# Kernel tuning notes

Hardware: AMD Instinct MI355X
Metric: run time of the kernel (lower is better)

Reference implementation:

```python
import math
import jax, jax.numpy as jnp
from jax import lax
import numpy as np

D_MODEL = 2048
BATCH = 4
SEQ = 2048
DEPTH = 4
DEC_BATCH = 2
DEC_SEQ = 16384

GRID_W = 64
NA_HEADS = 16
NA_HEAD_DIM = 64
NA_WIDTH = NA_HEADS * NA_HEAD_DIM
NA_KH_MAX = 8
NA_KW = 16
LRU_WIDTH = 512
LRU_BLOCKS = 8
LRU_BLOCK_DIM = LRU_WIDTH // LRU_BLOCKS
LRU_CONV = 4
LRU_C = 8.0
S5_WIDTH = 512
S5_GROUP = 16
S5_GROUPS = S5_WIDTH // S5_GROUP
S5_STATE = 64
MIX_WIDTH = NA_WIDTH + LRU_WIDTH + S5_WIDTH
IN_WIDTH = 3 * NA_WIDTH + 2 * LRU_WIDTH + S5_WIDTH
D_FF = 4 * D_MODEL
EPS = 1e-6


def _rmsnorm(x, g):
    xf = x.astype(jnp.float32)
    y = xf * lax.rsqrt(jnp.mean(xf * xf, axis=-1, keepdims=True) + EPS)
    return (y * g.astype(jnp.float32)).astype(x.dtype)


def _neighbourhood_attention(q, k, v, rpb):
    b, t, _ = q.shape
    rows = t // GRID_W
    kh = min(NA_KH_MAX, rows)
    shp = (b, rows, GRID_W, NA_HEADS, NA_HEAD_DIM)
    q = q.reshape(shp) * (NA_HEAD_DIM ** -0.5)
    k = k.reshape(shp)
    v = v.reshape(shp)
    cols = np.arange(GRID_W)
    col_start = np.clip(cols - NA_KW // 2, 0, GRID_W - NA_KW)
    col_idx = col_start[:, None] + np.arange(NA_KW)[None, :]
    dc_idx = col_idx - cols[:, None] + (NA_KW - 1)
    bias_cols = rpb[:, :, dc_idx]

    def row_block(r):
        rs = jnp.clip(r - kh // 2, 0, rows - kh)
        k_rows = lax.dynamic_slice_in_dim(k, rs, kh, axis=1)
        v_rows = lax.dynamic_slice_in_dim(v, rs, kh, axis=1)
        k_win = k_rows[:, :, col_idx]
        v_win = v_rows[:, :, col_idx]
        q_r = lax.dynamic_index_in_dim(q, r, axis=1, keepdims=False)
        s = jnp.einsum('bwhd,bawkhd->bwhak', q_r, k_win).astype(jnp.float32)
        dr = rs + jnp.arange(kh) - r + (NA_KH_MAX - 1)
        bias = jnp.take(bias_cols, dr, axis=1)
        s = s + jnp.transpose(bias, (2, 0, 1, 3)).astype(jnp.float32)[None]
        p = jax.nn.softmax(s.reshape(b, GRID_W, NA_HEADS, kh * NA_KW), axis=-1)
        p = p.reshape(b, GRID_W, NA_HEADS, kh, NA_KW).astype(v.dtype)
        return jnp.einsum('bwhak,bawkhd->bwhd', p, v_win)

    out = lax.map(row_block, jnp.arange(rows))
    return jnp.transpose(out, (1, 0, 2, 3, 4)).reshape(b, t, NA_WIDTH)


def _linear_scan(a, u, reverse):
    def combine(e1, e2):
        a1, b1 = e1
        a2, b2 = e2
        return a1 * a2, a2 * b1 + b2
    return lax.associative_scan(combine, (a, u), reverse=reverse, axis=1)[1]


def _rglru_direction(xc, w_a, b_a, w_x, b_x, lam, reverse):
    bsz, t, _ = xc.shape
    xb = xc.reshape(bsz, t, LRU_BLOCKS, LRU_BLOCK_DIM)
    r = jax.nn.sigmoid(jnp.einsum('btnj,njk->btnk', xb, w_a).reshape(bsz, t, LRU_WIDTH) + b_a)
    i = jax.nn.sigmoid(jnp.einsum('btnj,njk->btnk', xb, w_x).reshape(bsz, t, LRU_WIDTH) + b_x)
    log_a = LRU_C * r.astype(jnp.float32) * jax.nn.log_sigmoid(lam.astype(jnp.float32))
    a = jnp.exp(log_a)
    mult = jnp.sqrt(-jnp.expm1(2.0 * log_a))
    u = mult * (i * xc).astype(jnp.float32)
    return _linear_scan(a, u, reverse)


def _rglru_branch(xr, gate, conv_w, conv_b, w_a, b_a, w_x, b_x, lam):
    t = xr.shape[1]
    left = LRU_CONV // 2
    xp = jnp.pad(xr, ((0, 0), (left, LRU_CONV - 1 - left), (0, 0)))
    xc = sum(xp[:, j:j + t] * conv_w[j] for j in range(LRU_CONV)) + conv_b
    h = (_rglru_direction(xc, w_a[0], b_a[0], w_x[0], b_x[0], lam[0], False)
         + _rglru_direction(xc, w_a[1], b_a[1], w_x[1], b_x[1], lam[1], True))
    return h.astype(xr.dtype) * jax.nn.gelu(gate)


def _s5_direction(u, a_re, a_im, log_dt, b_re, b_im, c_re, c_im, reverse):
    f32 = jnp.float32
    a_re = a_re.astype(f32)
    a_im = a_im.astype(f32)
    b_re = b_re.astype(f32)
    b_im = b_im.astype(f32)
    dt = jnp.exp(log_dt.astype(f32))[:, None]
    mag = jnp.exp(a_re * dt)
    lb_re = mag * jnp.cos(a_im * dt)
    lb_im = mag * jnp.sin(a_im * dt)
    den = a_re * a_re + a_im * a_im
    n_re = lb_re - 1.0
    n_im = lb_im
    co_re = (n_re * a_re + n_im * a_im) / den
    co_im = (n_im * a_re - n_re * a_im) / den
    bb_re = co_re[..., None] * b_re - co_im[..., None] * b_im
    bb_im = co_re[..., None] * b_im + co_im[..., None] * b_re
    in_re = jnp.einsum('btgh,gph->btgp', u, bb_re)
    in_im = jnp.einsum('btgh,gph->btgp', u, bb_im)
    ar = jnp.broadcast_to(lb_re, in_re.shape)
    ai = jnp.broadcast_to(lb_im, in_re.shape)

    def combine(e1, e2):
        ar1, ai1, br1, bi1 = e1
        ar2, ai2, br2, bi2 = e2
        return (ar1 * ar2 - ai1 * ai2, ar1 * ai2 + ai1 * ar2,
                ar2 * br1 - ai2 * bi1 + br2, ar2 * bi1 + ai2 * br1 + bi2)

    _, _, s_re, s_im = lax.associative_scan(combine, (ar, ai, in_re, in_im), reverse=reverse, axis=1)
    return (jnp.einsum('btgp,ghp->btgh', s_re, c_re.astype(f32))
            - jnp.einsum('btgp,ghp->btgh', s_im, c_im.astype(f32)))


def _s5_branch(xs, a_re, a_im, log_dt, b_re, b_im, c_re, c_im, d, w_glu, b_glu):
    bsz, t, _ = xs.shape
    xf = xs.astype(jnp.float32)
    u = xf.reshape(bsz, t, S5_GROUPS, S5_GROUP)
    y = (_s5_direction(u, a_re[0], a_im[0], log_dt[0], b_re[0], b_im[0], c_re[0], c_im[0], False)
         + _s5_direction(u, a_re[1], a_im[1], log_dt[1], b_re[1], b_im[1], c_re[1], c_im[1], True))
    y = y.reshape(bsz, t, S5_WIDTH) + d.astype(jnp.float32) * xf
    y = jax.nn.gelu(y).astype(xs.dtype)
    return y * jax.nn.sigmoid(y @ w_glu + b_glu)


def _mixer(h, w_in, na_rpb, lru_conv_w, lru_conv_b, lru_w_a, lru_b_a, lru_w_x, lru_b_x, lru_lambda,
           s5_a_re, s5_a_im, s5_log_dt, s5_b_re, s5_b_im, s5_c_re, s5_c_im, s5_d, s5_w_glu, s5_b_glu,
           g_out, w_out):
    z = h @ w_in
    q, k, v, xr, gate, xs = jnp.split(
        z, [NA_WIDTH, 2 * NA_WIDTH, 3 * NA_WIDTH, 3 * NA_WIDTH + LRU_WIDTH, 3 * NA_WIDTH + 2 * LRU_WIDTH], axis=-1)
    ya = _neighbourhood_attention(q, k, v, na_rpb)
    yb = _rglru_branch(xr, gate, lru_conv_w, lru_conv_b, lru_w_a, lru_b_a, lru_w_x, lru_b_x, lru_lambda)
    yc = _s5_branch(xs, s5_a_re, s5_a_im, s5_log_dt, s5_b_re, s5_b_im, s5_c_re, s5_c_im, s5_d, s5_w_glu, s5_b_glu)
    ga, gb, gc = jnp.split(g_out, [NA_WIDTH, NA_WIDTH + LRU_WIDTH])
    y = jnp.concatenate([_rmsnorm(ya, ga), _rmsnorm(yb, gb), _rmsnorm(yc, gc)], axis=-1)
    return y @ w_out


def _trunk(x, norm_mix_g, w_in, na_rpb, lru_conv_w, lru_conv_b, lru_w_a, lru_b_a, lru_w_x, lru_b_x,
           lru_lambda, s5_a_re, s5_a_im, s5_log_dt, s5_b_re, s5_b_im, s5_c_re, s5_c_im, s5_d, s5_w_glu,
           s5_b_glu, g_out, w_out, norm_mlp_g, w_mlp_up, w_mlp_down, final_g):
    for l in range(DEPTH):
        h = _rmsnorm(x, norm_mix_g[l])
        x = x + _mixer(h, w_in[l], na_rpb[l], lru_conv_w[l], lru_conv_b[l], lru_w_a[l], lru_b_a[l],
                       lru_w_x[l], lru_b_x[l], lru_lambda[l], s5_a_re[l], s5_a_im[l], s5_log_dt[l],
                       s5_b_re[l], s5_b_im[l], s5_c_re[l], s5_c_im[l], s5_d[l], s5_w_glu[l], s5_b_glu[l],
                       g_out[l], w_out[l])
        h = _rmsnorm(x, norm_mlp_g[l])
        x = x + jnp.square(jax.nn.relu(h @ w_mlp_up[l])) @ w_mlp_down[l]
    return _rmsnorm(x, final_g)


def setup_inputs(seed: int = 0) -> dict:
    key = jax.random.key(seed)
    ks = jax.random.split(key, 32)
    f32 = jnp.float32
    L = DEPTH

    def nrm(k, shape, scale):
        return jax.random.normal(k, shape, f32) * scale

    x_prompt = nrm(ks[0], (BATCH, SEQ, D_MODEL), 1.0)
    x_sample = nrm(ks[1], (DEC_BATCH, DEC_SEQ, D_MODEL), 1.0)
    norm_mix_g = 1.0 + nrm(ks[2], (L, D_MODEL), 0.02)
    w_in = nrm(ks[3], (L, D_MODEL, IN_WIDTH), D_MODEL ** -0.5)
    na_rpb = nrm(ks[4], (L, NA_HEADS, 2 * NA_KH_MAX - 1, 2 * NA_KW - 1), 0.1)
    lru_conv_w = nrm(ks[5], (L, LRU_CONV, LRU_WIDTH), LRU_CONV ** -0.5)
    lru_conv_b = nrm(ks[6], (L, LRU_WIDTH), 0.01)
    lru_w_a = nrm(ks[7], (L, 2, LRU_BLOCKS, LRU_BLOCK_DIM, LRU_BLOCK_DIM), LRU_BLOCK_DIM ** -0.5)
    lru_b_a = nrm(ks[8], (L, 2, LRU_WIDTH), 0.01)
    lru_w_x = nrm(ks[9], (L, 2, LRU_BLOCKS, LRU_BLOCK_DIM, LRU_BLOCK_DIM), LRU_BLOCK_DIM ** -0.5)
    lru_b_x = nrm(ks[10], (L, 2, LRU_WIDTH), 0.01)
    a_pow = jax.random.uniform(ks[11], (L, 2, LRU_WIDTH), f32, 0.9, 0.999)
    s_l = a_pow ** (1.0 / LRU_C)
    lru_lambda = jnp.log(s_l) - jnp.log1p(-s_l)
    n_idx = jnp.arange(S5_STATE, dtype=f32)
    s5_a_re = -0.5 + nrm(ks[12], (L, 2, S5_GROUPS, S5_STATE), 0.01)
    s5_a_im = math.pi * n_idx + nrm(ks[13], (L, 2, S5_GROUPS, S5_STATE), 0.01)
    s5_log_dt = jax.random.uniform(ks[14], (L, 2, S5_GROUPS), f32, math.log(1e-3), math.log(1e-1))
    s5_b_re = nrm(ks[15], (L, 2, S5_GROUPS, S5_STATE, S5_GROUP), (2 * S5_GROUP) ** -0.5)
    s5_b_im = nrm(ks[16], (L, 2, S5_GROUPS, S5_STATE, S5_GROUP), (2 * S5_GROUP) ** -0.5)
    s5_c_re = nrm(ks[17], (L, 2, S5_GROUPS, S5_GROUP, S5_STATE), (2 * S5_STATE) ** -0.5)
    s5_c_im = nrm(ks[18], (L, 2, S5_GROUPS, S5_GROUP, S5_STATE), (2 * S5_STATE) ** -0.5)
    s5_d = nrm(ks[19], (L, S5_WIDTH), 1.0)
    s5_w_glu = nrm(ks[20], (L, S5_WIDTH, S5_WIDTH), S5_WIDTH ** -0.5)
    s5_b_glu = nrm(ks[21], (L, S5_WIDTH), 0.01)
    g_out = 1.0 + nrm(ks[22], (L, MIX_WIDTH), 0.02)
    w_out = nrm(ks[23], (L, MIX_WIDTH, D_MODEL), MIX_WIDTH ** -0.5)
    norm_mlp_g = 1.0 + nrm(ks[24], (L, D_MODEL), 0.02)
    w_mlp_up = nrm(ks[25], (L, D_MODEL, D_FF), D_MODEL ** -0.5)
    w_mlp_down = nrm(ks[26], (L, D_FF, D_MODEL), D_FF ** -0.5)
    final_g = 1.0 + nrm(ks[27], (D_MODEL,), 0.02)
    return {'x_prompt': x_prompt, 'x_sample': x_sample, 'norm_mix_g': norm_mix_g, 'w_in': w_in,
            'na_rpb': na_rpb, 'lru_conv_w': lru_conv_w, 'lru_conv_b': lru_conv_b, 'lru_w_a': lru_w_a,
            'lru_b_a': lru_b_a, 'lru_w_x': lru_w_x, 'lru_b_x': lru_b_x, 'lru_lambda': lru_lambda,
# ... rest of the reference not shown
```

## Files before the change

kernel.hip:

```cpp
#include <hip/hip_runtime.h>
#include <cstdio>
#include <cstdint>
namespace pg8 {
#define PG8_LAS __attribute__((address_space(3)))
typedef unsigned short bf16_t;
typedef short bf16x8 __attribute__((ext_vector_type(8)));
typedef float f32x4 __attribute__((ext_vector_type(4)));
typedef unsigned u32x4 __attribute__((ext_vector_type(4)));
constexpr int BM = 256, BK = 64, HALF = 128, HTB = HALF * BK * 2  , STAGE_BYTES = 8 * HTB, NXCD = 8, WGM = 8;

__host__ __device__ __forceinline__ int lds_byte(int r, int c) { const int st = (r >> 4) * 2 + (c >> 5), rr = r & 15, cc = c & 31, ob = rr * 64 + cc * 2; return st * 1024 + (ob ^ (((ob >> 9) & 1) << 5)); }
__host__ __device__ __forceinline__ void stage_rc(int b, int& R, int& C) { const int st = b / 1024, sb = b % 1024, swz = sb ^ (((sb >> 9) & 1) << 5); R = (st >> 1) * 16 + swz / 64; C = (st & 1) * 32 + (swz % 64) / 2; }
__host__ __device__ __forceinline__ int perm32(int rho) { const int n = rho >> 4, i = rho & 15; return 8 * (i >> 2) + 4 * n + (i & 3); }

struct Unit { int pm, pn; };
struct Gemm { const bf16_t* A; const bf16_t* Bt; int M, N, K; };

struct StaticOrder {
    int nM, nN, nwg, G, c;
    __host__ __device__ void init(int M, int N, int G_, int c_) { nM = M / BM; nN = N / BM; nwg = nM * nN; G = G_; c = c_; }
    __host__ __device__ bool next(int i, Unit& u) const {
        const long L = (long)i * G + c; if (L >= nwg) return false;
        int wgid = (int)L; { const int q = nwg / NXCD, r = nwg % NXCD, xcd = wgid % NXCD, off = wgid / NXCD; wgid = (xcd < r ? xcd * (q + 1) : r * (q + 1) + (xcd - r) * q) + off; }
        const int nig = WGM * nN, gid = wgid / nig, fm = gid * WGM, gsz = (nM - fm) < WGM ? (nM - fm) : WGM;
// ... 477 lines not shown
      if (gt < 4096) {
        const int dir = gt >> 11, g = (gt >> 6) & 31, p = gt & 63; const size_t ix = ((size_t)(l * 2 + dir) * 32 + g) * 64 + p;
        const double are = (double)a.in[I_ARE][ix], aim = (double)a.in[I_AIM][ix]; const double ldt = (double)a.in[I_LDT][(l * 2 + dir) * 32 + g];
        double e = 1.0; { const double x8 = ldt * 0.125; for (int n = 20; n >= 1; --n) e = 1.0 + e * x8 / (double)n; e = e * e; e = e * e; e = e * e; }
        const double dt = e;
        double mag = 1.0; { const double x = are * dt; for (int n = 14; n >= 1; --n) mag = 1.0 + mag * x / (double)n; }
        const double th = aim * dt; const double kq = __builtin_rint(th * 0.15915494309189535); const double r = th - kq * 6.283185307179586476925;
        const double r2 = r * r; double c = 1.0, s = 1.0;
        for (int n = 15; n >= 1; --n) { c = 1.0 - c * r2 / (double)((2 * n - 1) * (2 * n)); s = 1.0 - s * r2 / (double)((2 * n) * (2 * n + 1)); }
        s *= r;
        const double lbr = mag * c, lbi = mag * s, den = are * are + aim * aim, nre = lbr - 1.0, nim = lbi;
        const double cor = (nre * are + nim * aim) / den, coi = (nim * are - nre * aim) / den;
        float* tlb = (float*)(ws + WS_TLB) + (size_t)gt * 2; tlb[0] = (float)lbr; tlb[1] = (float)lbi;
        float* tbb = (float*)(ws + WS_TBB) + (size_t)gt * 32; const float* bre = a.in[I_BRE] + ix * 16; const float* bim = a.in[I_BIM] + ix * 16;
        bf16* bbf = (bf16*)(ws + WS_TBBF);
        for (int h = 0; h < 16; ++h) { const double br = (double)bre[h], bi = (double)bim[h]; const float vr = (float)(cor * br - coi * bi), vi = (float)(cor * bi + coi * br); tbb[h] = vr; tbb[16 + h] = vi;
            const int n = p & 15, gk0 = h >> 3, j = h & 7;
            const unsigned hr = f2bf(vr), hi_ = f2bf(vi); const unsigned lr = f2bf(vr - bf2f(hr)), li = f2bf(vi - bf2f(hi_));
            const size_t fr = ((size_t)((dir * 32 + g) * 8 + (p >> 4)) * 64) * 8, fi = ((size_t)((dir * 32 + g) * 8 + 4 + (p >> 4)) * 64) * 8;
            bbf[fr + (size_t)(n + 16 * gk0) * 8 + j] = (bf16)hr; bbf[fr + (size_t)(n + 16 * (gk0 + 2)) * 8 + j] = (bf16)lr;
            bbf[fi + (size_t)(n + 16 * gk0) * 8 + j] = (bf16)hi_; bbf[fi + (size_t)(n + 16 * (gk0 + 2)) * 8 + j] = (bf16)li; }
      } else if (gt < 4096 + 16384) {
        const int e = gt - 4096, lane_ = e & 63, ks = (e >> 6) & 3, g = (e >> 8) & 31, dir = e >> 13; const int h = lane_ & 15, gk = lane_ >> 4;
        const float* cre = a.in[I_CRE] + (((size_t)(l * 2 + dir) * 32 + g) * 16 + h) * 64; const float* cim = a.in[I_CIM] + (((size_t)(l * 2 + dir) * 32 + g) * 16 + h) * 64;
        bf16* cf = (bf16*)(ws + WS_TCF) + (size_t)e * 8;
        for (int j = 0; j < 8; ++j) { const int P = 16 * (j >> 1) + 4 * ks + gk; cf[j] = (bf16)f2bf((j & 1) ? -cim[P] : cre[P]); }
      } else if (gt >= 20480 && gt < 20480 + 16384) {
        const int e = gt - 20480, lane_ = e & 63, ks = (e >> 6) & 1, cb = (e >> 7) & 3, mat = (e >> 9) & 1, nb = (e >> 10) & 7, dir = e >> 13; const int n = lane_ & 15, gk = lane_ >> 4;
        const float* W = a.in[mat ? I_LWX : I_LWA] + ((size_t)(l * 2 + dir) * 8 + nb) * 4096 + (size_t)(32 * ks + 8 * gk) * 64 + 16 * cb + n;
        bf16* wf = (bf16*)(ws + WS_TWF) + (size_t)e * 8;
        for (int j = 0; j < 8; ++j) wf[j] = (bf16)f2bf(W[j * 64]);
      } }
    if (l == 0) { bf16* XB = (bf16*)(ws + WS_H); unsigned long long* SS = (unsigned long long*)(ws + WS_SSQ);
        for (int m0 = gw; m0 < NTOK; m0 += 2 * NGW) {
            f32x4 v[2][8];
#pragma unroll
            for (int r = 0; r < 2; ++r) { const int m = m0 + r * NGW; const f32x4* xr = (const f32x4*)x_row(a, 0, m < NTOK ? m : m0) + lane;
#pragma unroll
                for (int j = 0; j < 8; ++j) v[r][j] = xr[64 * j]; }
#pragma unroll
            for (int r = 0; r < 2; ++r) { const int m = m0 + r * NGW; float sq = 0.f;
#pragma unroll
                for (int j = 0; j < 8; ++j) sq += (v[r][j].x * v[r][j].x + v[r][j].y * v[r][j].y) + (v[r][j].z * v[r][j].z + v[r][j].w * v[r][j].w);
                sq = wave_sum(sq);
                if (m < NTOK) { if (lane == 0) SS[m] = (unsigned long long)(sq * 1048576.f + 0.5f);
                    v2u* o8 = (v2u*)(XB + (size_t)m * DM) + lane;
#pragma unroll
                    for (int j = 0; j < 8; ++j) { v2u o; o.x = pk2(v[r][j].x, v[r][j].y); o.y = pk2(v[r][j].z, v[r][j].w); o8[64 * j] = o; } } } } }
}

__device__ __forceinline__ void ph_na_simple(const Args& a, const Frame& F, int l) {
    int tid = threadIdx.x; asm volatile("" : "+v"(tid)); int lane = tid & 63; (void)lane;
    const bf16* Z = (const bf16*)(a.ws + WS_Z); bf16* Y = (bf16*)(a.ws + WS_Y);
    const float* rpb = a.in[I_RPB] + (size_t)l * 16 * 15 * 31;
    float* qs = (float*)(F.ldsg + RING_OFF) + F.wave * 64;
    const long U = (long)NTOK * 16; const long u0 = U * F.vcu / F.G, u1 = U * (F.vcu + 1) / F.G;
    for (long u = u0 + F.wave; u < u1; u += NWAVES) {
        const int tok = (int)(u >> 4), h = (int)(u & 15);
        int s0, T; seq_of(tok, s0, T); const int pos = tok - s0, r = pos >> 6, c = pos & 63, R = T >> 6;
        const int rs = min(max(r - 4, 0), R - 8), cs = min(max(c - 8, 0), 48);
        LDS_WAIT();
        qs[lane] = bf2f(Z[(size_t)tok * ZW + h * 64 + lane]);
        LDS_WAIT();
        float sc[2];
#pragma unroll
        for (int i = 0; i < 2; ++i) {
            const int kk = lane + 64 * i, krow = rs + (kk >> 4), kcol = cs + (kk & 15); const int ktok = s0 + krow * 64 + kcol;
            const v4u* kp = (const v4u*)(Z + (size_t)ktok * ZW + ZK + h * 64);
            float d = 0.f;
#pragma unroll
            for (int j = 0; j < 8; ++j) { const v4u w = kp[j]; const f32x4 q0 = *(const f32x4*)(qs + 8 * j), q1 = *(const f32x4*)(qs + 8 * j + 4);
                d += bflo(w.x) * q0.x + bfhi(w.x) * q0.y + bflo(w.y) * q0.z + bfhi(w.y) * q0.w + bflo(w.z) * q1.x + bfhi(w.z) * q1.y + bflo(w.w) * q1.z + bfhi(w.w) * q1.w; }
            sc[i] = d * 0.125f + rpb[(h * 15 + (krow - r + 7)) * 31 + (kcol - c + 15)];
        }
        const float m = wave_max(fmaxf(sc[0], sc[1])); const float p0 = __expf(sc[0] - m), p1 = __expf(sc[1] - m); const float sum = wave_sum(p0 + p1);
        float acc = 0.f;
        for (int kk = 0; kk < 128; ++kk) {
            const float p = __shfl(kk < 64 ? p0 : p1, kk & 63);
            const int krow = rs + (kk >> 4), kcol = cs + (kk & 15); const int vtok = s0 + krow * 64 + kcol;
            acc += p * bf2f(Z[(size_t)vtok * ZW + ZV + h * 64 + lane]);
        }
// ... 15 lines not shown
    const bf16* Z = (const bf16*)(a.ws + WS_Z); bf16* Y = (bf16*)(a.ws + WS_Y);
    constexpr int KR = 0, VR = 73728, BIAS = 147456, MRG = 149504;
    LAS unsigned char* L = F.lds;
    const int w = F.wave, qt = w & 3, half = w >> 2, q = lane & 15, g = lane >> 4;
    const int c0 = 16 * qt, kc0 = (qt == 0) ? 0 : (qt == 1 ? 8 : (qt == 2 ? 24 : 32)), c = c0 + q, cs = min(max(c - 8, 0), 48);
    const int NIT = (NTOK / 64) * 16; const int i0 = (int)((long)NIT * F.vcu / F.G), i1 = (int)((long)NIT * (F.vcu + 1) / F.G);
#define NA_ITEM(it_, s0_, R_, h_, r_) do { if ((it_) < 2048) { const int _col = (it_) >> 5; r_ = (it_) & 31; R_ = 32; s0_ = (_col >> 4) * 2048; h_ = _col & 15; } \
        else { const int _j = (it_) - 2048, _col = _j >> 8; r_ = _j & 255; R_ = 256; s0_ = 8192 + (_col >> 4) * 16384; h_ = _col & 15; } } while (0)
#define NA_SWZ(col_) (((((col_) >> 3) & 3) << 1) | (((col_) >> 1) & 1))
#define NA_ROW_DMA(zoff_, row_, slotbase_) do { \
        _Pragma("unroll") for (int _j = 0; _j < 2; ++_j) { const int _col = c0 + 8 * _j + (lane >> 3); \
            const bf16* _gp = Z + (size_t)(s0 + (row_) * 64 + _col) * ZW + (zoff_) + h * 64 + (((lane & 7) ^ NA_SWZ(_col)) * 8); \
            glds16_asm(_gp, (unsigned)(size_t)(L + (slotbase_) + (c0 + 8 * _j) * 128)); } } while (0)
#define NA_BAR() asm volatile("s_barrier" ::: "memory")
    pg8::bf16x8 qn0, qn1;
    { int s0, R, h, r; NA_ITEM(i0, s0, R, h, r); const bf16* qp = Z + (size_t)(s0 + r * 64 + c) * ZW + h * 64 + 8 * g; qn0 = *(const pg8::bf16x8*)qp; qn1 = *(const pg8::bf16x8*)(qp + 32); }
    v2u st0, st1, st2, st3; bf16* stp = Y;
    st0 = st1 = st2 = st3 = (v2u){0u, 0u};
    int it = i0;
    while (it < i1) {
        int s0, R, h, r0; NA_ITEM(it, s0, R, h, r0);
        const int m = min(R - r0, i1 - it);
        {
            const int rs = min(max(r0 - 4, 0), R - 8);
#pragma unroll
            for (int i = 0; i < 16; ++i) { const int id = w * 16 + i, t = id >> 6, ri = (id >> 3) & 7, j8 = id & 7, row = rs + ri;
                const int colw = 8 * j8 + (lane >> 3);
                const bf16* gp = Z + (size_t)(s0 + row * 64 + colw) * ZW + (t ? ZV : ZK) + h * 64 + (((lane & 7) ^ NA_SWZ(colw)) * 8);
                glds16_asm(gp, (unsigned)(size_t)(L + (t ? VR : KR) + (row % 9) * 8192 + j8 * 1024)); }
            if (tid < 465) ((LAS float*)(L + BIAS))[tid] = a.in[I_RPB][((size_t)l * 16 + h) * 465 + tid];
            VM_WAIT(); LDS_WAIT();
            __syncthreads();
        }
        if (half == 1) NA_BAR();
        for (int j = 0; j < m; ++j) {
            const int r = r0 + j, rs = min(max(r - 4, 0), R - 8);
            pg8::bf16x8 qf0 = qn0, qf1 = qn1;
            asm volatile("" : "+v"(qf0), "+v"(qf1) :: "memory");
            if (half == 1 && j > 0) { *(v2u*)(stp) = st0; *(v2u*)(stp + 16) = st1; *(v2u*)(stp + 32) = st2; *(v2u*)(stp + 48) = st3; }
            if (it + j + 1 < i1) {
                int s0n, Rn, hn, rn; NA_ITEM(it + j + 1, s0n, Rn, hn, rn);
                if (half == 0 && j + 1 < m) { const int rsn = min(max(rn - 4, 0), Rn - 8); if (rsn > rs) { NA_ROW_DMA(ZK, rsn + 7, KR + ((rsn + 7) % 9) * 8192); NA_ROW_DMA(ZV, rsn + 7, VR + ((rsn + 7) % 9) * 8192); } }
                const bf16* qp = Z + (size_t)(s0n + rn * 64 + c) * ZW + hn * 64 + 8 * g; qn0 = *(const pg8::bf16x8*)qp; qn1 = *(const pg8::bf16x8*)(qp + 32);
            }
            const int tokrow0 = s0 + r * 64;
            f32x4 sc[4][2];
            pg8::bf16x8 kf[4][2][2];
#pragma unroll
            for (int kk = 0; kk < 4; ++kk) { const int row = rs + 4 * half + kk; const LAS unsigned char* kb = L + KR + (row % 9) * 8192;
#pragma unroll
                for (int blk = 0; blk < 2; ++blk) { const int col = kc0 + 8 * (q >> 2) + 4 * blk + (q & 3); const int sw = NA_SWZ(col);
                    kf[kk][blk][0] = *(const LAS pg8::bf16x8*)(kb + col * 128 + ((g ^ sw) * 16)); kf[kk][blk][1] = *(const LAS pg8::bf16x8*)(kb + col * 128 + (((4 + g) ^ sw) * 16)); } }
            const LAS float* bh = (const LAS float*)(L + BIAS) + (rs + 4 * half - r + 7) * 31;
            float bv[4][2][4];
#pragma unroll
            for (int blk = 0; blk < 2; ++blk)
#pragma unroll
                for (int rg = 0; rg < 4; ++rg) { const int dc = min(max(kc0 + 8 * g + 4 * blk + rg - c + 15, 0), 30);
#pragma unroll
                    for (int kk = 0; kk < 4; ++kk) bv[kk][blk][rg] = bh[kk * 31 + dc]; }
            __builtin_amdgcn_sched_barrier(0);
#pragma unroll
            for (int kk = 0; kk < 4; ++kk)
#pragma unroll
                for (int blk = 0; blk < 2; ++blk) sc[kk][blk] = __builtin_amdgcn_mfma_f32_16x16x32_bf16(kf[kk][blk][0], qf0, (f32x4){0.f, 0.f, 0.f, 0.f}, 0, 0, 0);
#pragma unroll
            for (int kk = 0; kk < 4; ++kk)
#pragma unroll
                for (int blk = 0; blk < 2; ++blk) sc[kk][blk] = __builtin_amdgcn_mfma_f32_16x16x32_bf16(kf[kk][blk][1], qf1, sc[kk][blk], 0, 0, 0);
            __builtin_amdgcn_sched_barrier(0);
            float mx = -INFINITY;
#pragma unroll
            for (int kk = 0; kk < 4; ++kk)
#pragma unroll
                for (int blk = 0; blk < 2; ++blk)
#pragma unroll
                    for (int rg = 0; rg < 4; ++rg) { const int col = kc0 + 8 * g + 4 * blk + rg; const bool valid = (unsigned)(col - cs) < 16u;
                        const float s = valid ? sc[kk][blk][rg] * 0.125f + bv[kk][blk][rg] : -INFINITY; sc[kk][blk][rg] = s; mx = fmaxf(mx, s); }
            mx = fmaxf(mx, __shfl_xor(mx, 16)); mx = fmaxf(mx, __shfl_xor(mx, 32));
            LDS_WAIT();
            __syncthreads();
            pg8::bf16x8 vfr[4][4];
#pragma unroll
            for (int kk = 0; kk < 4; ++kk) { const int row = rs + 4 * half + kk;
                const int colv = kc0 + 8 * g + ((lane & 15) >> 2), sw0 = NA_SWZ(colv), sw1 = NA_SWZ(colv + 4), pq = lane & 3;
                const LAS unsigned char* vb0 = L + VR + (row % 9) * 8192 + colv * 128 + (pq & 1) * 8; const LAS unsigned char* vb1 = vb0 + 512;
#pragma unroll
                for (int db = 0; db < 4; ++db) { const int ch = 2 * db + (pq >> 1);
                    const s16x4_t lo = __builtin_amdgcn_ds_read_tr16_b64_v4i16((LAS s16x4_t*)(vb0 + ((ch ^ sw0) * 16))), hi = __builtin_amdgcn_ds_read_tr16_b64_v4i16((LAS s16x4_t*)(vb1 + ((ch ^ sw1) * 16)));
                    vfr[kk][db] = __builtin_shufflevector(lo, hi, 0, 1, 2, 3, 4, 5, 6, 7); } }
            __builtin_amdgcn_sched_barrier(0);
            float sum = 0.f; pg8::bf16x8 pf[4];
#pragma unroll
            for (int kk = 0; kk < 4; ++kk) { float p[8];
#pragma unroll
                for (int blk = 0; blk < 2; ++blk)
#pragma unroll
                    for (int rg = 0; rg < 4; ++rg) { const float e = __expf(sc[kk][blk][rg] - mx); p[4 * blk + rg] = e; sum += e; }
                v4u wv; wv.x = pk2(p[0], p[1]); wv.y = pk2(p[2], p[3]); wv.z = pk2(p[4], p[5]); wv.w = pk2(p[6], p[7]); pf[kk] = __builtin_bit_cast(pg8::bf16x8, wv); }
            sum += __shfl_xor(sum, 16); sum += __shfl_xor(sum, 32);
            f32x4 o[4];
#pragma unroll
            for (int db = 0; db < 4; ++db) o[db] = (f32x4){0.f, 0.f, 0.f, 0.f};
#pragma unroll
            for (int kk = 0; kk < 4; ++kk)
#pragma unroll
                for (int db = 0; db < 4; ++db) o[db] = __builtin_amdgcn_mfma_f32_16x16x32_bf16(vfr[kk][db], pf[kk], o[db], 0, 0, 0);
            LAS unsigned char* mg = L + MRG + (qt * 64 + lane) * 48;
            if (half == 0) {
                v4u w0, w1; w0.x = pk2(o[0][0], o[0][1]); w0.y = pk2(o[0][2], o[0][3]); w0.z = pk2(o[1][0], o[1][1]); w0.w = pk2(o[1][2], o[1][3]);
                w1.x = pk2(o[2][0], o[2][1]); w1.y = pk2(o[2][2], o[2][3]); w1.z = pk2(o[3][0], o[3][1]); w1.w = pk2(o[3][2], o[3][3]);
                *(LAS v4u*)mg = w0; *(LAS v4u*)(mg + 16) = w1; *(LAS f32x2*)(mg + 32) = (f32x2){mx, sum};
                VM_WAIT();
            } else {
                const v4u w0 = *(const LAS v4u*)mg, w1 = *(const LAS v4u*)(mg + 16); const f32x2 ml = *(const LAS f32x2*)(mg + 32);
                const float mm = fmaxf(mx, ml.x), a0 = __expf(mx - mm), a1 = __expf(ml.x - mm); const float inv = frcp(sum * a0 + ml.y * a1);
                const float sa = a0 * inv, sb = a1 * inv;
                stp = Y + (size_t)(tokrow0 + c) * DM + h * 64 + 4 * g;
                st0.x = pk2(o[0][0] * sa + bflo(w0.x) * sb, o[0][1] * sa + bfhi(w0.x) * sb); st0.y = pk2(o[0][2] * sa + bflo(w0.y) * sb, o[0][3] * sa + bfhi(w0.y) * sb);
                st1.x = pk2(o[1][0] * sa + bflo(w0.z) * sb, o[1][1] * sa + bfhi(w0.z) * sb); st1.y = pk2(o[1][2] * sa + bflo(w0.w) * sb, o[1][3] * sa + bfhi(w0.w) * sb);
                st2.x = pk2(o[2][0] * sa + bflo(w1.x) * sb, o[2][1] * sa + bfhi(w1.x) * sb); st2.y = pk2(o[2][2] * sa + bflo(w1.y) * sb, o[2][3] * sa + bfhi(w1.y) * sb);
                st3.x = pk2(o[3][0] * sa + bflo(w1.z) * sb, o[3][1] * sa + bfhi(w1.z) * sb); st3.y = pk2(o[3][2] * sa + bflo(w1.w) * sb, o[3][3] * sa + bfhi(w1.w) * sb);
            }
            LDS_WAIT();
            __syncthreads();
        }
        if (half == 1) { *(v2u*)(stp) = st0; *(v2u*)(stp + 16) = st1; *(v2u*)(stp + 32) = st2; *(v2u*)(stp + 48) = st3; }
        if (half == 0) NA_BAR();
        it += m;
    }
#undef NA_BAR
#undef NA_ROW_DMA
#undef NA_SWZ
#undef NA_ITEM
    VM_WAIT(); LDS_WAIT();
    __syncthreads();
}

template <int MODE> __device__ __forceinline__ void ph_lru_simple(const Args& a, const Frame& F, int l) {
    int tid = threadIdx.x; asm volatile("" : "+v"(tid)); int lane = tid & 63; (void)lane;
    const bf16* Z = (const bf16*)(a.ws + WS_Z); bf16* Y = (bf16*)(a.ws + WS_Y); float* HF = (float*)(a.ws + WS_HF);
    float* agg = (float*)(a.ws + WS_LAGG); const float* cin = (const float*)(a.ws + WS_LCIN);
    float* xc = (float*)(F.ldsg + RING_OFF);
    const int c = tid, n = c >> 6, k = c & 63;
    float cw[4];
#pragma unroll
    for (int j = 0; j < 4; ++j) cw[j] = a.in[I_CW][((size_t)l * 4 + j) * 512 + c];
    const float cb = a.in[I_CB][(size_t)l * 512 + c];
    for (int ch = F.vcu; ch < NLCH; ch += F.G) {
// ... 301 lines not shown
            for (int j = 0; j < 16; ++j) { const int pos = seg * 16 + j, ch = c0 + (dir ? nc - 1 - pos : pos); cin[((size_t)ch * 2 + dir) * 512 + c] = carry; carry = v[j].x * carry + v[j].y; }
        } else {
            it -= NL_LONG + NL_SHORT;
            const bool lg = it < NS_LONG; if (!lg) it -= NS_LONG;
            const int W = lg ? (16384 / SCH / 16) : (2048 / SCH / 16); const int seg = it & (W - 1), chain = it / W;
            const int p = chain & 63, g = (chain >> 6) & 31, dir = (chain >> 11) & 1, sq = chain >> 12; const int s0 = lg ? 8192 + sq * 16384 : sq * 2048, T = lg ? 16384 : 2048; const int c0 = s0 / SCH, nc = T / SCH;
            const float* TLB = (const float*)(a.ws + WS_TLB); const f32x2* E = (const f32x2*)(a.ws + WS_SEND); f32x2* CIN = (f32x2*)(a.ws + WS_SCIN);
            float pr = TLB[((size_t)(dir * 32 + g) * 64 + p) * 2], pi = TLB[((size_t)(dir * 32 + g) * 64 + p) * 2 + 1];
            static_assert(SCH == 64, "lb^SCH by 6 squarings");
#pragma unroll
            for (int i = 0; i < 6; ++i) { const float nr = pr * pr - pi * pi, ni = 2.f * pr * pi; pr = nr; pi = ni; }
            f32x2 v[16]; float Br = 0.f, Bi = 0.f;
#pragma unroll
            for (int j = 0; j < 16; ++j) { const int pos = seg * 16 + j, ch = c0 + (dir ? nc - 1 - pos : pos); v[j] = E[(((size_t)ch * 2 + dir) * 32 + g) * 64 + p]; }
#pragma unroll
            for (int j = 0; j < 16; ++j) { const float nr = pr * Br - pi * Bi + v[j].x, ni = pr * Bi + pi * Br + v[j].y; Br = nr; Bi = ni; }
            float Ar = pr, Ai = pi;
#pragma unroll
            for (int i = 0; i < 4; ++i) { const float nr = Ar * Ar - Ai * Ai, ni = 2.f * Ar * Ai; Ar = nr; Ai = ni; }
            for (int off = 1; off < W; off <<= 1) { const float Apr = __shfl_up(Ar, off, 64), Api = __shfl_up(Ai, off, 64), Bpr = __shfl_up(Br, off, 64), Bpi = __shfl_up(Bi, off, 64);
                if (seg >= off) { const float nbr = Ar * Bpr - Ai * Bpi + Br, nbi = Ar * Bpi + Ai * Bpr + Bi, nar = Ar * Apr - Ai * Api, nai = Ar * Api + Ai * Apr; Br = nbr; Bi = nbi; Ar = nar; Ai = nai; } }
            float cr = __shfl_up(Br, 1, 64), ci = __shfl_up(Bi, 1, 64); if (seg == 0) { cr = 0.f; ci = 0.f; }
#pragma unroll
            for (int j = 0; j < 16; ++j) { const int pos = seg * 16 + j, ch = c0 + (dir ? nc - 1 - pos : pos); CIN[(((size_t)ch * 2 + dir) * 32 + g) * 64 + p] = (f32x2){cr, ci};
                const float nr = pr * cr - pi * ci + v[j].x, ni = pr * ci + pi * cr + v[j].y; cr = nr; ci = ni; }
        }
    }
}

__device__ __forceinline__ void ph_groupnorm(const Args& a, const Frame& F, int l, bf16* dst = nullptr) {
    int tid = threadIdx.x; asm volatile("" : "+v"(tid)); int lane = tid & 63; (void)lane;
    bf16* Y = (bf16*)(a.ws + WS_Y); const float* g = a.in[I_GOUT] + (size_t)l * DM;
    const int gw = F.vcu * NWAVES + F.wave, NGW = F.G * NWAVES;
    static_assert(NTOK % (256 * NWAVES * 4) == 0 || true, "");
    for (int m0 = gw; m0 < NTOK; m0 += 4 * NGW) {
        v4u w[4][4];
#pragma unroll
        for (int r = 0; r < 4; ++r) { const int m = m0 + r * NGW; const v4u* yr = (const v4u*)(Y + (size_t)(m < NTOK ? m : m0) * DM) + lane;
#pragma unroll
            for (int j = 0; j < 4; ++j) w[r][j] = yr[64 * j]; }
        f32x4 g0[4], g1[4];
#pragma unroll
        for (int j = 0; j < 4; ++j) { const f32x4* gp = (const f32x4*)(g + 8 * (lane + 64 * j)); g0[j] = gp[0]; g1[j] = gp[1]; }
#pragma unroll
        for (int r = 0; r < 4; ++r) { const int m = m0 + r * NGW; float ss[4];
#pragma unroll
            for (int j = 0; j < 4; ++j) { float sq = 0.f;
#pragma unroll
                for (int q = 0; q < 4; ++q) { const float lo = bflo(w[r][j][q]), hi = bfhi(w[r][j][q]); sq += lo * lo + hi * hi; }
                ss[j] = sq; }
            const float sa = wave_sum(ss[0] + ss[1]), sb = wave_sum(ss[2]), sc = wave_sum(ss[3]);
            const float ra = 1.f / sqrtf(sa * (1.f / 1024.f) + EPS), rb = 1.f / sqrtf(sb * (1.f / 512.f) + EPS), rc = 1.f / sqrtf(sc * (1.f / 512.f) + EPS);
            if (m < NTOK) {
                v4u* yo = (dst ? (v4u*)(dst + (size_t)m * DM) : (v4u*)(Y + (size_t)m * DM)) + lane;
#pragma unroll
                for (int j = 0; j < 4; ++j) { const float rr = j < 2 ? ra : (j == 2 ? rb : rc);
                    v4u o; o.x = pk2(bflo(w[r][j].x) * rr * g0[j].x, bfhi(w[r][j].x) * rr * g0[j].y); o.y = pk2(bflo(w[r][j].y) * rr * g0[j].z, bfhi(w[r][j].y) * rr * g0[j].w);
                    o.z = pk2(bflo(w[r][j].z) * rr * g1[j].x, bfhi(w[r][j].z) * rr * g1[j].y); o.w = pk2(bflo(w[r][j].w) * rr * g1[j].z, bfhi(w[r][j].w) * rr * g1[j].w);
                    yo[64 * j] = o; } } }
    }
}

__device__ __forceinline__ void ph_norm2(const Args& a, const Frame& F, int l) {
    int tid = threadIdx.x; asm volatile("" : "+v"(tid)); int lane = tid & 63; (void)lane;
    const int gw = F.vcu * NWAVES + F.wave, NGW = F.G * NWAVES; const float* g = a.in[I_NLG] + (size_t)l * DM; bf16* H = (bf16*)(a.ws + WS_H);
    for (int m = gw; m < NTOK; m += NGW) norm_row_bf16(a.out + (size_t)m * DM, g, H + (size_t)m * DM, lane);
}
__device__ __forceinline__ void ph_final(const Args& a, const Frame& F, float* dst = nullptr) {
    int tid = threadIdx.x; asm volatile("" : "+v"(tid)); int lane = tid & 63; (void)lane;
    const int gw = F.vcu * NWAVES + F.wave, NGW = F.G * NWAVES; const f32x4* gr = (const f32x4*)a.in[I_FING] + lane;
    for (int m0 = gw; m0 < NTOK; m0 += 2 * NGW) {
        f32x4 v[2][8];
#pragma unroll
        for (int r = 0; r < 2; ++r) { const int m = m0 + r * NGW; const f32x4* xr = (const f32x4*)(a.out + (size_t)(m < NTOK ? m : m0) * DM) + lane;
#pragma unroll
            for (int j = 0; j < 8; ++j) v[r][j] = xr[64 * j]; }
#pragma unroll
        for (int r = 0; r < 2; ++r) { const int m = m0 + r * NGW; float sq = 0.f;
#pragma unroll
            for (int j = 0; j < 8; ++j) sq += (v[r][j].x * v[r][j].x + v[r][j].y * v[r][j].y) + (v[r][j].z * v[r][j].z + v[r][j].w * v[r][j].w);
            const float rstd = 1.f / sqrtf(wave_sum(sq) * (1.f / DM) + EPS);
            if (m < NTOK) { f32x4* xo = (dst ? (f32x4*)(dst + (size_t)m * DM) : (f32x4*)(a.out + (size_t)m * DM)) + lane;
#pragma unroll
                for (int j = 0; j < 8; ++j) xo[64 * j] = v[r][j] * rstd * gr[64 * j]; } }
    }
}

__global__ void __launch_bounds__(NTHR, 2) mk_fwd(Args args) {
    extern __shared__ __attribute__((aligned(16))) unsigned char lds[];
    Frame F; F.lds = (LAS unsigned char*)lds; F.ldsg = lds;
    F.tid = threadIdx.x; F.lane = F.tid & 63; F.wave = __builtin_amdgcn_readfirstlane(F.tid >> 6);
    F.G = gridDim.x; { const int bx = blockIdx.x; F.vcu = (F.G % 8 == 0) ? (bx % 8) * (F.G / 8) + bx / 8 : bx; }
    volatile LAS unsigned* MISC = (volatile LAS unsigned*)(F.lds + MISC_OFF);
    for (int u = F.tid; u < (LDS_BYTES - LDSCTL_OFF) / 4; u += NTHR) ((LAS unsigned*)(F.lds + LDSCTL_OFF))[u] = 0u;
    __syncthreads();
    unsigned char* ws = args.ws;
    XcdBarrier bar; bar.bar = (unsigned*)(ws + WS_CTL) + CW_BAR; bar.x = 0; bar.st = nullptr;
#if MK_ONE_LAUNCH
    bar = xcd_barrier_post((unsigned*)(ws + WS_CTL) + CW_BAR, MISC + 8);
#endif
    const int lo = args.ph_lo, hi = args.ph_hi;
#define IN(k) (lo <= (k) && (k) < hi)
#if MK_ONE_LAUNCH
#if PROBE_BAR2
#define SEAM(k) do { if (IN(k) && IN((k) + 1)) { xcd_barrier(bar); xcd_barrier(bar); } } while (0)
#else
#define SEAM(k) do { if (IN(k) && IN((k) + 1)) xcd_barrier(bar); } while (0)
#endif
#else
#define SEAM(k) do { } while (0)
#endif
    for (int l = 0; l < DEPTH; ++l) {
        const int pb = l * PH_PER_LAYER;
        if (IN(pb + 0)) { ph_prologue(args, F, l);
#if PROBE_PRO2
            __syncthreads(); ph_prologue(args, F, l);
#endif
// ... 109 lines not shown
```

Before: 15.16 ms.

## Fold NA bias into MFMA accumulator init, use exp2 softmax and MFMA row sums

In the neighbourhood-attention kernel, the relative-position bias (pre-scaled by 8) and the column mask are loaded into registers once per row block. For interior rows they become the accumulator initial value of the QK MFMA, so the per-element bias add and mask are skipped. The softmax scale is merged into an exp2 FMA, and the row sum is computed with an MFMA against a ones vector instead of shuffles. Separately, the two-row and four-row unrolled normalization loops (x conversion, out-norm, final norm) are collapsed back to one row per iteration, which gives up some memory-level parallelism for lower register pressure.

```diff
diff --git a/kernel.hip b/kernel.hip
--- a/kernel.hip
+++ b/kernel.hip
@@ -533,21 +533,7 @@
         for (int j = 0; j < 8; ++j) wf[j] = (bf16)f2bf(W[j * 64]);
       } }
     if (l == 0) { bf16* XB = (bf16*)(ws + WS_H); unsigned long long* SS = (unsigned long long*)(ws + WS_SSQ);
-        for (int m0 = gw; m0 < NTOK; m0 += 2 * NGW) {
-            f32x4 v[2][8];
-#pragma unroll
-            for (int r = 0; r < 2; ++r) { const int m = m0 + r * NGW; const f32x4* xr = (const f32x4*)x_row(a, 0, m < NTOK ? m : m0) + lane;
-#pragma unroll
-                for (int j = 0; j < 8; ++j) v[r][j] = xr[64 * j]; }
-#pragma unroll
-            for (int r = 0; r < 2; ++r) { const int m = m0 + r * NGW; float sq = 0.f;
-#pragma unroll
-                for (int j = 0; j < 8; ++j) sq += (v[r][j].x * v[r][j].x + v[r][j].y * v[r][j].y) + (v[r][j].z * v[r][j].z + v[r][j].w * v[r][j].w);
-                sq = wave_sum(sq);
-                if (m < NTOK) { if (lane == 0) SS[m] = (unsigned long long)(sq * 1048576.f + 0.5f);
-                    v2u* o8 = (v2u*)(XB + (size_t)m * DM) + lane;
-#pragma unroll
-                    for (int j = 0; j < 8; ++j) { v2u o; o.x = pk2(v[r][j].x, v[r][j].y); o.y = pk2(v[r][j].z, v[r][j].w); o8[64 * j] = o; } } } } }
+        for (int m = gw; m < NTOK; m += NGW) xb_row(x_row(a, 0, m), XB + (size_t)m * DM, SS + m, lane); }
 }
 
 __device__ __forceinline__ void ph_na_simple(const Args& a, const Frame& F, int l) {
@@ -629,6 +615,15 @@
             VM_WAIT(); LDS_WAIT();
             __syncthreads();
         }
+        float ti[4][2][4];
+        { const LAS float* bt = (const LAS float*)(L + BIAS);
+#pragma unroll
+          for (int kk = 0; kk < 4; ++kk)
+#pragma unroll
+              for (int blk = 0; blk < 2; ++blk)
+#pragma unroll
+                  for (int rg = 0; rg < 4; ++rg) { const int col = kc0 + 8 * g + 4 * blk + rg; const int dc = min(max(col - c + 15, 0), 30); const bool valid = (unsigned)(col - cs) < 16u;
+                      ti[kk][blk][rg] = valid ? 8.f * bt[(kk + 4 * half + 3) * 31 + dc] : -INFINITY; } }
         if (half == 1) NA_BAR();
         for (int j = 0; j < m; ++j) {
             const int r = r0 + j, rs = min(max(r - 4, 0), R - 8);
@@ -648,32 +643,35 @@
 #pragma unroll
                 for (int blk = 0; blk < 2; ++blk) { const int col = kc0 + 8 * (q >> 2) + 4 * blk + (q & 3); const int sw = NA_SWZ(col);
                     kf[kk][blk][0] = *(const LAS pg8::bf16x8*)(kb + col * 128 + ((g ^ sw) * 16)); kf[kk][blk][1] = *(const LAS pg8::bf16x8*)(kb + col * 128 + (((4 + g) ^ sw) * 16)); } }
-            const LAS float* bh = (const LAS float*)(L + BIAS) + (rs + 4 * half - r + 7) * 31;
-            float bv[4][2][4];
-#pragma unroll
-            for (int blk = 0; blk < 2; ++blk)
-#pragma unroll
-                for (int rg = 0; rg < 4; ++rg) { const int dc = min(max(kc0 + 8 * g + 4 * blk + rg - c + 15, 0), 30);
-#pragma unroll
-                    for (int kk = 0; kk < 4; ++kk) bv[kk][blk][rg] = bh[kk * 31 + dc]; }
+            const bool interior = (rs == r - 4);
             __builtin_amdgcn_sched_barrier(0);
 #pragma unroll
             for (int kk = 0; kk < 4; ++kk)
 #pragma unroll
-                for (int blk = 0; blk < 2; ++blk) sc[kk][blk] = __builtin_amdgcn_mfma_f32_16x16x32_bf16(kf[kk][blk][0], qf0, (f32x4){0.f, 0.f, 0.f, 0.f}, 0, 0, 0);
+                for (int blk = 0; blk < 2; ++blk) { f32x4 ini = (f32x4){0.f, 0.f, 0.f, 0.f};
+                    if (interior) ini = (f32x4){ti[kk][blk][0], ti[kk][blk][1], ti[kk][blk][2], ti[kk][blk][3]};
+                    sc[kk][blk] = __builtin_amdgcn_mfma_f32_16x16x32_bf16(kf[kk][blk][0], qf0, ini, 0, 0, 0); }
 #pragma unroll
             for (int kk = 0; kk < 4; ++kk)
 #pragma unroll
                 for (int blk = 0; blk < 2; ++blk) sc[kk][blk] = __builtin_amdgcn_mfma_f32_16x16x32_bf16(kf[kk][blk][1], qf1, sc[kk][blk], 0, 0, 0);
             __builtin_amdgcn_sched_barrier(0);
+            if (!interior) {
+                const LAS float* bh = (const LAS float*)(L + BIAS) + (rs + 4 * half - r + 7) * 31;
+#pragma unroll
+                for (int blk = 0; blk < 2; ++blk)
+#pragma unroll
+                    for (int rg = 0; rg < 4; ++rg) { const int col = kc0 + 8 * g + 4 * blk + rg; const int dc = min(max(col - c + 15, 0), 30); const bool valid = (unsigned)(col - cs) < 16u;
+#pragma unroll
+                        for (int kk = 0; kk < 4; ++kk) sc[kk][blk][rg] = valid ? sc[kk][blk][rg] + 8.f * bh[kk * 31 + dc] : -INFINITY; }
+            }
             float mx = -INFINITY;
 #pragma unroll
             for (int kk = 0; kk < 4; ++kk)
 #pragma unroll
                 for (int blk = 0; blk < 2; ++blk)
 #pragma unroll
-                    for (int rg = 0; rg < 4; ++rg) { const int col = kc0 + 8 * g + 4 * blk + rg; const bool valid = (unsigned)(col - cs) < 16u;
-                        const float s = valid ? sc[kk][blk][rg] * 0.125f + bv[kk][blk][rg] : -INFINITY; sc[kk][blk][rg] = s; mx = fmaxf(mx, s); }
+                    for (int rg = 0; rg < 4; ++rg) mx = fmaxf(mx, sc[kk][blk][rg]);
             mx = fmaxf(mx, __shfl_xor(mx, 16)); mx = fmaxf(mx, __shfl_xor(mx, 32));
             LDS_WAIT();
             __syncthreads();
@@ -687,15 +685,21 @@
                     const s16x4_t lo = __builtin_amdgcn_ds_read_tr16_b64_v4i16((LAS s16x4_t*)(vb0 + ((ch ^ sw0) * 16))), hi = __builtin_amdgcn_ds_read_tr16_b64_v4i16((LAS s16x4_t*)(vb1 + ((ch ^ sw1) * 16)));
                     vfr[kk][db] = __builtin_shufflevector(lo, hi, 0, 1, 2, 3, 4, 5, 6, 7); } }
             __builtin_amdgcn_sched_barrier(0);
-            float sum = 0.f; pg8::bf16x8 pf[4];
+            pg8::bf16x8 pf[4];
+            constexpr float CS = 0.125f * 1.4426950408889634f;
+            const float nm = -mx * CS;
 #pragma unroll
             for (int kk = 0; kk < 4; ++kk) { float p[8];
 #pragma unroll
                 for (int blk = 0; blk < 2; ++blk)
 #pragma unroll
-                    for (int rg = 0; rg < 4; ++rg) { const float e = __expf(sc[kk][blk][rg] - mx); p[4 * blk + rg] = e; sum += e; }
+                    for (int rg = 0; rg < 4; ++rg) p[4 * blk + rg] = __builtin_amdgcn_exp2f(__builtin_fmaf(sc[kk][blk][rg], CS, nm));
                 v4u wv; wv.x = pk2(p[0], p[1]); wv.y = pk2(p[2], p[3]); wv.z = pk2(p[4], p[5]); wv.w = pk2(p[6], p[7]); pf[kk] = __builtin_bit_cast(pg8::bf16x8, wv); }
-            sum += __shfl_xor(sum, 16); sum += __shfl_xor(sum, 32);
+            f32x4 osum = (f32x4){0.f, 0.f, 0.f, 0.f};
+            { const v4u onesw = (v4u){0x3f803f80u, 0x3f803f80u, 0x3f803f80u, 0x3f803f80u}; const pg8::bf16x8 ones = __builtin_bit_cast(pg8::bf16x8, onesw);
+#pragma unroll
+              for (int kk = 0; kk < 4; ++kk) osum = __builtin_amdgcn_mfma_f32_16x16x32_bf16(ones, pf[kk], osum, 0, 0, 0); }
+            const float sum = osum[0];
             f32x4 o[4];
 #pragma unroll
             for (int db = 0; db < 4; ++db) o[db] = (f32x4){0.f, 0.f, 0.f, 0.f};
@@ -711,7 +715,7 @@
                 VM_WAIT();
             } else {
                 const v4u w0 = *(const LAS v4u*)mg, w1 = *(const LAS v4u*)(mg + 16); const f32x2 ml = *(const LAS f32x2*)(mg + 32);
-                const float mm = fmaxf(mx, ml.x), a0 = __expf(mx - mm), a1 = __expf(ml.x - mm); const float inv = frcp(sum * a0 + ml.y * a1);
+                const float mm = fmaxf(mx, ml.x), a0 = __builtin_amdgcn_exp2f((mx - mm) * CS), a1 = __builtin_amdgcn_exp2f((ml.x - mm) * CS); const float inv = frcp(sum * a0 + ml.y * a1);
                 const float sa = a0 * inv, sb = a1 * inv;
                 stp = Y + (size_t)(tokrow0 + c) * DM + h * 64 + 4 * g;
                 st0.x = pk2(o[0][0] * sa + bflo(w0.x) * sb, o[0][1] * sa + bfhi(w0.x) * sb); st0.y = pk2(o[0][2] * sa + bflo(w0.y) * sb, o[0][3] * sa + bfhi(w0.y) * sb);
@@ -1079,32 +1083,21 @@
     int tid = threadIdx.x; asm volatile("" : "+v"(tid)); int lane = tid & 63; (void)lane;
     bf16* Y = (bf16*)(a.ws + WS_Y); const float* g = a.in[I_GOUT] + (size_t)l * DM;
     const int gw = F.vcu * NWAVES + F.wave, NGW = F.G * NWAVES;
-    static_assert(NTOK % (256 * NWAVES * 4) == 0 || true, "");
-    for (int m0 = gw; m0 < NTOK; m0 += 4 * NGW) {
-        v4u w[4][4];
-#pragma unroll
-        for (int r = 0; r < 4; ++r) { const int m = m0 + r * NGW; const v4u* yr = (const v4u*)(Y + (size_t)(m < NTOK ? m : m0) * DM) + lane;
-#pragma unroll
-            for (int j = 0; j < 4; ++j) w[r][j] = yr[64 * j]; }
-        f32x4 g0[4], g1[4];
-#pragma unroll
-        for (int j = 0; j < 4; ++j) { const f32x4* gp = (const f32x4*)(g + 8 * (lane + 64 * j)); g0[j] = gp[0]; g1[j] = gp[1]; }
-#pragma unroll
-        for (int r = 0; r < 4; ++r) { const int m = m0 + r * NGW; float ss[4];
-#pragma unroll
-            for (int j = 0; j < 4; ++j) { float sq = 0.f;
-#pragma unroll
-                for (int q = 0; q < 4; ++q) { const float lo = bflo(w[r][j][q]), hi = bfhi(w[r][j][q]); sq += lo * lo + hi * hi; }
-                ss[j] = sq; }
-            const float sa = wave_sum(ss[0] + ss[1]), sb = wave_sum(ss[2]), sc = wave_sum(ss[3]);
-            const float ra = 1.f / sqrtf(sa * (1.f / 1024.f) + EPS), rb = 1.f / sqrtf(sb * (1.f / 512.f) + EPS), rc = 1.f / sqrtf(sc * (1.f / 512.f) + EPS);
-            if (m < NTOK) {
-                v4u* yo = (dst ? (v4u*)(dst + (size_t)m * DM) : (v4u*)(Y + (size_t)m * DM)) + lane;
-#pragma unroll
-                for (int j = 0; j < 4; ++j) { const float rr = j < 2 ? ra : (j == 2 ? rb : rc);
-                    v4u o; o.x = pk2(bflo(w[r][j].x) * rr * g0[j].x, bfhi(w[r][j].x) * rr * g0[j].y); o.y = pk2(bflo(w[r][j].y) * rr * g0[j].z, bfhi(w[r][j].y) * rr * g0[j].w);
-                    o.z = pk2(bflo(w[r][j].z) * rr * g1[j].x, bfhi(w[r][j].z) * rr * g1[j].y); o.w = pk2(bflo(w[r][j].w) * rr * g1[j].z, bfhi(w[r][j].w) * rr * g1[j].w);
-                    yo[64 * j] = o; } } }
+    for (int m = gw; m < NTOK; m += NGW) {
+        v4u* yr = (v4u*)(Y + (size_t)m * DM) + lane;
+        v4u w[4]; float ss[4];
+#pragma unroll
+        for (int j = 0; j < 4; ++j) { w[j] = yr[64 * j]; float s = 0.f;
+#pragma unroll
+            for (int q = 0; q < 4; ++q) { const float lo = bflo(w[j][q]), hi = bfhi(w[j][q]); s += lo * lo + hi * hi; }
+            ss[j] = s; }
+        const float sa = wave_sum(ss[0] + ss[1]), sb = wave_sum(ss[2]), sc = wave_sum(ss[3]);
+        const float ra = 1.f / sqrtf(sa * (1.f / 1024.f) + EPS), rb = 1.f / sqrtf(sb * (1.f / 512.f) + EPS), rc = 1.f / sqrtf(sc * (1.f / 512.f) + EPS);
+#pragma unroll
+        for (int j = 0; j < 4; ++j) { const float r = j < 2 ? ra : (j == 2 ? rb : rc); const f32x4* gp = (const f32x4*)(g + 8 * (lane + 64 * j)); const f32x4 g0 = gp[0], g1 = gp[1];
+            v4u o; o.x = pk2(bflo(w[j].x) * r * g0.x, bfhi(w[j].x) * r * g0.y); o.y = pk2(bflo(w[j].y) * r * g0.z, bfhi(w[j].y) * r * g0.w);
+            o.z = pk2(bflo(w[j].z) * r * g1.x, bfhi(w[j].z) * r * g1.y); o.w = pk2(bflo(w[j].w) * r * g1.z, bfhi(w[j].w) * r * g1.w);
+            if (dst) ((v4u*)(dst + (size_t)m * DM) + lane)[64 * j] = o; else yr[64 * j] = o; }
     }
 }
 
@@ -1116,20 +1109,13 @@
 __device__ __forceinline__ void ph_final(const Args& a, const Frame& F, float* dst = nullptr) {
     int tid = threadIdx.x; asm volatile("" : "+v"(tid)); int lane = tid & 63; (void)lane;
     const int gw = F.vcu * NWAVES + F.wave, NGW = F.G * NWAVES; const f32x4* gr = (const f32x4*)a.in[I_FING] + lane;
-    for (int m0 = gw; m0 < NTOK; m0 += 2 * NGW) {
-        f32x4 v[2][8];
-#pragma unroll
-        for (int r = 0; r < 2; ++r) { const int m = m0 + r * NGW; const f32x4* xr = (const f32x4*)(a.out + (size_t)(m < NTOK ? m : m0) * DM) + lane;
-#pragma unroll
-            for (int j = 0; j < 8; ++j) v[r][j] = xr[64 * j]; }
-#pragma unroll
-        for (int r = 0; r < 2; ++r) { const int m = m0 + r * NGW; float sq = 0.f;
-#pragma unroll
-            for (int j = 0; j < 8; ++j) sq += (v[r][j].x * v[r][j].x + v[r][j].y * v[r][j].y) + (v[r][j].z * v[r][j].z + v[r][j].w * v[r][j].w);
-            const float rstd = 1.f / sqrtf(wave_sum(sq) * (1.f / DM) + EPS);
-            if (m < NTOK) { f32x4* xo = (dst ? (f32x4*)(dst + (size_t)m * DM) : (f32x4*)(a.out + (size_t)m * DM)) + lane;
-#pragma unroll
-                for (int j = 0; j < 8; ++j) xo[64 * j] = v[r][j] * rstd * gr[64 * j]; } }
+    for (int m = gw; m < NTOK; m += NGW) {
+        f32x4* xr = (f32x4*)(a.out + (size_t)m * DM) + lane; f32x4 v[8]; float s = 0.f;
+#pragma unroll
+        for (int j = 0; j < 8; ++j) { v[j] = xr[64 * j]; s += (v[j].x * v[j].x + v[j].y * v[j].y) + (v[j].z * v[j].z + v[j].w * v[j].w); }
+        const float rstd = 1.f / sqrtf(wave_sum(s) * (1.f / DM) + EPS);
+#pragma unroll
+        for (int j = 0; j < 8; ++j) { if (dst) ((f32x4*)(dst + (size_t)m * DM) + lane)[64 * j] = v[j] * rstd * gr[64 * j]; else xr[64 * j] = v[j] * rstd * gr[64 * j]; }
     }
 }
 
```

Result: no change. 15.16 ms (-0.0%).
